# Kernel tuning notes

Hardware: AMD Instinct MI355X
Metric: run time of the kernel (lower is better)

## Reference

```python
import jax
import jax.numpy as jnp
from jax import lax

D_MODEL = 1024
BATCH = 32
SEQ = 2048
DEPTH = 2
DEC_BATCH = 32
DEC_SEQ = 32
PAST_LEN = 1024

CHUNK = 64
N_EVEN = (DEPTH + 1) // 2
N_ODD = DEPTH // 2
FOX_HEAD_DIM = 64
FOX_HEADS = D_MODEL // 128
FOX_WIDTH = FOX_HEADS * FOX_HEAD_DIM
FORGET_BIAS = 3.0
POOL_WINDOWS = (2, 4, 8, 16)
POOL_GROUPS = len(POOL_WINDOWS)
POOL_WIDTH = D_MODEL // 2
POOL_GROUP_DIM = POOL_WIDTH // POOL_GROUPS
POOL_HIST = max(POOL_WINDOWS) - 1
EVEN_IN = 3 * FOX_WIDTH + FOX_HEADS + POOL_WIDTH
MIX_WIDTH = FOX_WIDTH + POOL_WIDTH
SGU_CHUNK = 128
SGU_WIDTH = D_MODEL
SGU_GROUPS = 8
SGU_GROUP_DIM = SGU_WIDTH // SGU_GROUPS
D_FF = ((8 * D_MODEL // 3) + 255) // 256 * 256
Q_BLOCK = 128
EPS = 1e-6


def rms_norm(x, g):
    xf = x.astype(jnp.float32)
    y = xf * lax.rsqrt(jnp.mean(xf * xf, axis=-1, keepdims=True) + EPS)
    return (y * g.astype(jnp.float32)).astype(x.dtype)


def swiglu(h, w_in, w_down):
    gate, up = jnp.split(h @ w_in, 2, axis=-1)
    return (jax.nn.silu(gate) * up) @ w_down


def even_proj(h, w_in, b_f):
    B, T, _ = h.shape
    z = h @ w_in
    q = z[..., :FOX_WIDTH].reshape(B, T, FOX_HEADS, FOX_HEAD_DIM)
    k = z[..., FOX_WIDTH:2 * FOX_WIDTH].reshape(B, T, FOX_HEADS, FOX_HEAD_DIM)
    v = z[..., 2 * FOX_WIDTH:3 * FOX_WIDTH].reshape(B, T, FOX_HEADS, FOX_HEAD_DIM)
    f_logit = z[..., 3 * FOX_WIDTH:3 * FOX_WIDTH + FOX_HEADS] + b_f
    logf = jax.nn.log_sigmoid(f_logit.astype(jnp.float32))
    u = z[..., 3 * FOX_WIDTH + FOX_HEADS:]
    return q, k, v, logf, u


def fox_attend(q, cq, qpos, k, ck, kpos, v):
    s = jnp.einsum('bqhd,bkhd->bhqk', q, k).astype(jnp.float32) * (FOX_HEAD_DIM ** -0.5)
    s = s + jnp.transpose(cq, (0, 2, 1))[:, :, :, None] - jnp.transpose(ck, (0, 2, 1))[:, :, None, :]
    s = jnp.where(kpos[None, :] <= qpos[:, None], s, -jnp.inf)
    p = jax.nn.softmax(s, axis=-1)
    return jnp.einsum('bhqk,bkhd->bqhd', p.astype(v.dtype), v)


def fox_prompt(q, k, v, logf):
    B, S, H, Dh = q.shape
    c = jnp.cumsum(logf.astype(jnp.float32), axis=1)
    nb = S // Q_BLOCK
    pos = jnp.arange(S)
    qb = q.reshape(B, nb, Q_BLOCK, H, Dh).transpose(1, 0, 2, 3, 4)
    cb = c.reshape(B, nb, Q_BLOCK, H).transpose(1, 0, 2, 3)
    pb = pos.reshape(nb, Q_BLOCK)
    out = lax.map(lambda a: fox_attend(a[0], a[1], a[2], k, c, pos, v), (qb, cb, pb))
    return out.transpose(1, 0, 2, 3, 4).reshape(B, S, H * Dh)


def fox_sample(q, k, v, logf, k_past, v_past, logf_past):
    B, T, H, Dh = q.shape
    P = k_past.shape[1]
    k_all = jnp.concatenate([k_past, k], axis=1)
    v_all = jnp.concatenate([v_past, v], axis=1)
    c = jnp.cumsum(jnp.concatenate([logf_past.astype(jnp.float32), logf], axis=1), axis=1)
    kpos = jnp.arange(P + T)
    qpos = P + jnp.arange(T)
    out = fox_attend(q, c[:, P:], qpos, k_all, c, kpos, v_all)
    return out.reshape(B, T, H * Dh)


def pool_mix(u_ext, pos, w_grp, scale):
    B = u_ext.shape[0]
    T = pos.shape[0]
    uf = u_ext.astype(jnp.float32)
    cs = jnp.cumsum(jnp.pad(uf, ((0, 0), (1, 0), (0, 0))), axis=1)
    end = cs[:, POOL_HIST + 1:]
    u_new = uf[:, POOL_HIST:]
    outs = []
    for g, w in enumerate(POOL_WINDOWS):
        sl = slice(g * POOL_GROUP_DIM, (g + 1) * POOL_GROUP_DIM)
        win_sum = end[:, :, sl] - cs[:, POOL_HIST + 1 - w:POOL_HIST + 1 - w + T, sl]
        cnt = jnp.minimum(w, pos + 1).astype(jnp.float32)[None, :, None]
        outs.append(win_sum / cnt - u_new[:, :, sl])
    d = jnp.stack(outs, axis=2)
    y = jnp.einsum('btgc,gcd->btgd', d, w_grp.astype(jnp.float32)).reshape(B, T, POOL_WIDTH)
    return (y * scale.astype(jnp.float32)).astype(u_ext.dtype)


def sgu_mask(n):
    idx = jnp.arange(n) // CHUNK
    return idx[None, :] <= idx[:, None]


def sgu_proj(h, w_in, norm_g):
    zu, zv = jnp.split(jax.nn.gelu(h @ w_in), 2, axis=-1)
    return zu, rms_norm(zv, norm_g)


def sgu_prompt(zu, zv, w_s, b_s):
    B, S, _ = zu.shape
    n = S // SGU_CHUNK
    w = jnp.where(sgu_mask(SGU_CHUNK)[None], w_s, 0)
    vb = zv.reshape(B, n, SGU_CHUNK, SGU_GROUPS, SGU_GROUP_DIM)
    mix = jnp.einsum('gts,bnsgc->bntgc', w, vb) + b_s.T[:, :, None]
    return zu * mix.reshape(B, S, SGU_WIDTH)


def sgu_sample(zu, zv, w_s, b_s):
    B, T, _ = zu.shape
    w = jnp.where(sgu_mask(T)[None], w_s[:, :T, :T], 0)
    vb = zv.reshape(B, T, SGU_GROUPS, SGU_GROUP_DIM)
    mix = jnp.einsum('gts,bsgc->btgc', w, vb) + b_s[:, :T].T[:, :, None]
    return zu * mix.reshape(B, T, SGU_WIDTH)


def setup_inputs(seed: int = 0) -> dict:
    key = jax.random.key(seed)
    ks = jax.random.split(key, 20)
    f32 = jnp.float32

    def nrm(k, shape, scale):
        return jax.random.normal(k, shape, f32) * scale

    return {
        "x_prompt": nrm(ks[0], (BATCH, SEQ, D_MODEL), 1.0),
        "x_sample": nrm(ks[1], (DEC_BATCH, DEC_SEQ, D_MODEL), 1.0),
        "cache_k": nrm(ks[2], (N_EVEN, DEC_BATCH, PAST_LEN, FOX_HEADS, FOX_HEAD_DIM), 1.0),
        "cache_v": nrm(ks[3], (N_EVEN, DEC_BATCH, PAST_LEN, FOX_HEADS, FOX_HEAD_DIM), 1.0),
        "cache_logf": jax.nn.log_sigmoid(FORGET_BIAS + nrm(ks[4], (N_EVEN, DEC_BATCH, PAST_LEN, FOX_HEADS), 0.5)),
        "state_pool": nrm(ks[5], (N_EVEN, DEC_BATCH, POOL_HIST, POOL_WIDTH), 1.0),
        "norm_g": 1.0 + nrm(ks[6], (DEPTH, 3, D_MODEL), 0.05),
        "ffn_w_in": nrm(ks[7], (DEPTH, 2, D_MODEL, 2 * D_FF), D_MODEL ** -0.5),
        "ffn_w_down": nrm(ks[8], (DEPTH, 2, D_FF, D_MODEL), D_FF ** -0.5),
        "even_w_in": nrm(ks[9], (N_EVEN, D_MODEL, EVEN_IN), D_MODEL ** -0.5),
        "even_b_f": FORGET_BIAS + nrm(ks[10], (N_EVEN, FOX_HEADS), 0.5),
        "pool_w": nrm(ks[11], (N_EVEN, POOL_GROUPS, POOL_GROUP_DIM, POOL_GROUP_DIM), POOL_GROUP_DIM ** -0.5),
        "pool_scale": 1.0 + nrm(ks[12], (N_EVEN, POOL_WIDTH), 0.1),
        "even_w_out": nrm(ks[13], (N_EVEN, MIX_WIDTH, D_MODEL), MIX_WIDTH ** -0.5),
        "sgu_w_in": nrm(ks[14], (N_ODD, D_MODEL, 2 * SGU_WIDTH), D_MODEL ** -0.5),
        "sgu_norm_g": 1.0 + nrm(ks[15], (N_ODD, SGU_WIDTH), 0.05),
        "sgu_w_s": nrm(ks[16], (N_ODD, SGU_GROUPS, SGU_CHUNK, SGU_CHUNK), SGU_CHUNK ** -0.5),
        "sgu_b_s": 1.0 + nrm(ks[17], (N_ODD, SGU_GROUPS, SGU_CHUNK), 0.1),
        "sgu_w_out": nrm(ks[18], (N_ODD, SGU_WIDTH, D_MODEL), SGU_WIDTH ** -0.5),
        "final_g": 1.0 + nrm(ks[19], (D_MODEL,), 0.05),
    }


def reference(x_prompt, x_sample, cache_k, cache_v, cache_logf, state_pool, norm_g, ffn_w_in, ffn_w_down,
              even_w_in, even_b_f, pool_w, pool_scale, even_w_out, sgu_w_in, sgu_norm_g, sgu_w_s, sgu_b_s,
              sgu_w_out, final_g):
    xp, xs = x_prompt, x_sample
    B, S, _ = xp.shape
    Bs, T, _ = xs.shape
    P = cache_k.shape[2]
    pos_p = jnp.arange(S)
    pos_s = P + jnp.arange(T)
    kp_l, vp_l, fp_l, up_l = [], [], [], []
    ks_l, vs_l, fs_l, us_l, zs_l = [], [], [], [], []
    for l in range(DEPTH):
        xp = xp + 0.5 * swiglu(rms_norm(xp, norm_g[l, 0]), ffn_w_in[l, 0], ffn_w_down[l, 0])
        xs = xs + 0.5 * swiglu(rms_norm(xs, norm_g[l, 0]), ffn_w_in[l, 0], ffn_w_down[l, 0])
        hp = rms_norm(xp, norm_g[l, 1])
        hs = rms_norm(xs, norm_g[l, 1])
        if l % 2 == 0:
            e = l // 2
            q, k, v, lf, u = even_proj(hp, even_w_in[e], even_b_f[e])
            att = fox_prompt(q, k, v, lf)
            u_ext = jnp.concatenate([jnp.zeros((B, POOL_HIST, POOL_WIDTH), u.dtype), u], axis=1)
            pool = pool_mix(u_ext, pos_p, pool_w[e], pool_scale[e])
            xp = xp + jnp.concatenate([att, pool], axis=-1) @ even_w_out[e]
            kp_l.append(k); vp_l.append(v); fp_l.append(lf); up_l.append(u_ext[:, -POOL_HIST:])
            q, k, v, lf, u = even_proj(hs, even_w_in[e], even_b_f[e])
            att = fox_sample(q, k, v, lf, cache_k[e], cache_v[e], cache_logf[e])
            u_ext = jnp.concatenate([state_pool[e], u], axis=1)
            pool = pool_mix(u_ext, pos_s, pool_w[e], pool_scale[e])
            xs = xs + jnp.concatenate([att, pool], axis=-1) @ even_w_out[e]
            ks_l.append(k); vs_l.append(v); fs_l.append(lf); us_l.append(u_ext[:, -POOL_HIST:])
        else:
            o = l // 2
            zu, zv = sgu_proj(hp, sgu_w_in[o], sgu_norm_g[o])
            xp = xp + sgu_prompt(zu, zv, sgu_w_s[o], sgu_b_s[o]) @ sgu_w_out[o]
            zu, zv = sgu_proj(hs, sgu_w_in[o], sgu_norm_g[o])
            xs = xs + sgu_sample(zu, zv, sgu_w_s[o], sgu_b_s[o]) @ sgu_w_out[o]
            zs_l.append(zv)
        xp = xp + 0.5 * swiglu(rms_norm(xp, norm_g[l, 2]), ffn_w_in[l, 1], ffn_w_down[l, 1])
        xs = xs + 0.5 * swiglu(rms_norm(xs, norm_g[l, 2]), ffn_w_in[l, 1], ffn_w_down[l, 1])
    y_prompt = rms_norm(xp, final_g)
    y_sample = rms_norm(xs, final_g)
    return (y_prompt, y_sample, jnp.stack(kp_l), jnp.stack(vp_l), jnp.stack(fp_l), jnp.stack(up_l),
            jnp.stack(ks_l), jnp.stack(vs_l), jnp.stack(fs_l), jnp.stack(us_l), jnp.stack(zs_l))
```

## Files before the change

### kernel.hip

```cpp
#include <hip/hip_runtime.h>
#include <hip/hip_cooperative_groups.h>
#include <cstdio>
#include <cstdint>
namespace cg = cooperative_groups;

#define LAS __attribute__((address_space(3)))
typedef unsigned short bf16_t;
typedef short bf16x8 __attribute__((ext_vector_type(8)));
typedef float f32x4 __attribute__((ext_vector_type(4)));
typedef float f32x16 __attribute__((ext_vector_type(16)));
typedef unsigned u32x4 __attribute__((ext_vector_type(4)));
typedef unsigned u32x2 __attribute__((ext_vector_type(2)));

constexpr int DM = 1024, MP = 65536, MS = 1024, MT = MP + MS, DFF = 2816, NFF = 5632;
constexpr int SEQ = 2048, TS = 32, PAST = 1024;
constexpr float EPS = 1e-6f, LOG2E = 1.4426950408889634f, QSCALE = 0.125f * 1.4426950408889634f;
constexpr size_t OFF_Y = 0, OFF_KP = 68157440, OFF_VP = 101711872, OFF_FP = 135266304, OFF_PP = 135790592,
                 OFF_KS = 136036352, OFF_VS = 136560640, OFF_FS = 137084928, OFF_PS = 137093120, OFF_ZS = 137338880;
constexpr size_t WS_W1 = 0;
constexpr size_t WS_W2 = WS_W1 + (size_t)4 * NFF * DM * 2;
constexpr size_t WS_WEIN = WS_W2 + (size_t)4 * DM * DFF * 2;
constexpr size_t WS_WF = WS_WEIN + (size_t)2048 * DM * 2;
constexpr size_t WS_WEOUT = WS_WF + (size_t)16 * DM * 2;
constexpr size_t WS_WSIN = WS_WEOUT + (size_t)DM * DM * 2;
// ... 6 lines not shown
constexpr size_t WS_MIX = WS_XB + (size_t)MT * DM * 2;
constexpr size_t WS_R1 = WS_MIX + (size_t)MT * DM * 2;
constexpr size_t WS_BAR = WS_R1 + (size_t)MT * DFF * 2;
constexpr size_t WS_END = WS_BAR + 16384;
constexpr int LDS_BYTES = 147456;

struct Args {
    const float* in[20];
    float* out;
    unsigned char* ws;
};

typedef float f32x2_t __attribute__((ext_vector_type(2))); typedef __bf16 bf16x2_t __attribute__((ext_vector_type(2)));
__device__ __forceinline__ unsigned pk_bf16(float lo, float hi) { const f32x2_t v = {lo, hi}; const bf16x2_t b = __builtin_convertvector(v, bf16x2_t); return __builtin_bit_cast(unsigned, b); }
__device__ __forceinline__ int fresh_tid() { int t = threadIdx.x; asm volatile("" : "+v"(t)); return t; }
__device__ __forceinline__ float bf_lo(unsigned w) { return __uint_as_float(w << 16); }
__device__ __forceinline__ float bf_hi(unsigned w) { return __uint_as_float(w & 0xffff0000u); }
__device__ __forceinline__ float fexp2(float x) { return __builtin_amdgcn_exp2f(x); }
__device__ __forceinline__ float frcp(float x) { return __builtin_amdgcn_rcpf(x); }
__device__ __forceinline__ float wave_sum(float v) {
#pragma unroll
    for (int o = 1; o < 64; o <<= 1) v += __shfl_xor(v, o);
    return v;
}
__device__ __forceinline__ float row_rstd(const float* SS, int row) {
    const f32x4* p = (const f32x4*)(SS + (size_t)row * 16);
    const f32x4 a = p[0], b = p[1], c = p[2], d = p[3];
    const float s = ((a.x + a.y) + (a.z + a.w)) + ((b.x + b.y) + (b.z + b.w)) + ((c.x + c.y) + (c.z + c.w)) + ((d.x + d.y) + (d.z + d.w));
    return rsqrtf(s * (1.0f / 1024.0f) + EPS);
}
typedef float f32x2 __attribute__((ext_vector_type(2)));
__device__ __forceinline__ f32x2 swiglu2(f32x2 g, f32x2 u, float k1, float rs2) {
    const f32x2 a = g * k1; f32x2 e; e.x = fexp2(a.x); e.y = fexp2(a.y);
    const f32x2 d = e + 1.0f; f32x2 r; r.x = frcp(d.x); r.y = frcp(d.y);
    return (g * u) * (r * rs2);
}
__device__ __forceinline__ f32x2 gelu2(f32x2 x) {
    const f32x2 p = (x * x) * 0.044715f + 1.0f; const f32x2 a = (x * p) * (-LOG2E * 1.5957691216057308f);
    f32x2 e; e.x = fexp2(a.x); e.y = fexp2(a.y); const f32x2 d = e + 1.0f; f32x2 r; r.x = frcp(d.x); r.y = frcp(d.y);
    return x * r;
}
__device__ __forceinline__ float silu_mul(float g, float u) { return g * frcp(1.0f + fexp2(-LOG2E * g)) * u; }
__device__ __forceinline__ float gelu_tanh(float x) { const float t = x + 0.044715f * x * x * x; return x * frcp(1.0f + fexp2(-LOG2E * 1.5957691216057308f * t)); }

namespace pg8 {
#define PG8_LAS __attribute__((address_space(3)))
constexpr int BM = 256, BK = 64, HALF = 128, HTB = HALF * BK * 2, STAGE_BYTES = 8 * HTB, NXCD = 8, WGM = 8;
__host__ __device__ __forceinline__ int lds_byte(int r, int c) { const int st = (r >> 4) * 2 + (c >> 5), rr = r & 15, cc = c & 31, ob = rr * 64 + cc * 2; return st * 1024 + (ob ^ (((ob >> 9) & 1) << 5)); }
__host__ __device__ __forceinline__ void stage_rc(int b, int& R, int& C) { const int st = b / 1024, sb = b % 1024, swz = sb ^ (((sb >> 9) & 1) << 5); R = (st >> 1) * 16 + swz / 64; C = (st & 1) * 32 + (swz % 64) / 2; }
__host__ __device__ __forceinline__ int perm32(int rho) { const int n = rho >> 4, i = rho & 15; return 8 * (i >> 2) + 4 * n + (i & 3); }
struct Unit { int pm, pn; };
struct Gemm { const bf16_t* A; const bf16_t* Bt; int M, N, K; };
struct StaticOrder {
    int nM, nN, nwg, G, c;
    __host__ __device__ void init(int M, int N, int G_, int c_) { nM = M / BM; nN = N / BM; nwg = nM * nN; G = G_; c = c_; }
    __host__ __device__ bool next(int i, Unit& u) const {
        const long L = (long)i * G + c; if (L >= nwg) return false;
        int wgid = (int)L; { const int q = nwg / NXCD, r = nwg % NXCD, xcd = wgid % NXCD, off = wgid / NXCD; wgid = (xcd < r ? xcd * (q + 1) : r * (q + 1) + (xcd - r) * q) + off; }
        const int nig = WGM * nN, gid = wgid / nig, fm = gid * WGM, gsz = (nM - fm) < WGM ? (nM - fm) : WGM;
        u.pm = fm + ((wgid % nig) % gsz); u.pn = (wgid % nig) / gsz; return true;
    }
    __device__ __forceinline__ void a_ready(const Unit&) const {}
    __device__ __forceinline__ void done(const Unit&) const {}
};
template <class Epi, class Sched, bool ALIGN_EPI = false, bool SP2 = false>
__device__ __forceinline__ void gemm_phase(PG8_LAS unsigned char* lds, const Gemm g, const Sched& S, const Epi& E) {
    const int tid = fresh_tid(), wid = __builtin_amdgcn_readfirstlane(tid >> 6), lane = tid & 63, wr = wid >> 2, wc = wid & 3, fr = lane & 15, fq = lane >> 4;
    const int K = g.K, nt = K / BK;
    unsigned voffA[2], voffB[2];
#pragma unroll
    for (int i = 0; i < 2; ++i) { int R, C; stage_rc(tid * 16 + i * 8192, R, C); const int Rb = Epi::PERM ? ((R & ~31) + perm32(R & 31)) : R;
        voffA[i] = (unsigned)(R * K + C) * 2u; voffB[i] = (unsigned)(Rb * K + C) * 2u; }
    const size_t kstep = (size_t)(BK * 2);
    const size_t hstep = (size_t)HALF * K * 2;
    const size_t tstep = 2 * hstep;
    const unsigned ldsw = (unsigned)wid * 1024u;
    const int aoff = lds_byte(wr * 64 + fr, fq * 8), boff = lds_byte(wc * 32 + fr, fq * 8);
#define PG8_SA(b, h) (((b) * 2 + (h)) * HTB)
#define PG8_SB(b, h) ((4 + (b) * 2 + (h)) * HTB)
#define PG8_STAGE(bufoff, gbase, voff) do { _Pragma("unroll") for (int _i = 0; _i < 2; ++_i) \
        __builtin_amdgcn_global_load_lds((const unsigned*)((const char*)(gbase) + (voff)[_i]), (PG8_LAS unsigned*)(lds + (bufoff) + ldsw + _i * 8192), 16, 0, 0); } while (0)
#define PG8_LDA(dst, b, h) do { _Pragma("unroll") for (int m = 0; m < 4; ++m) _Pragma("unroll") for (int k = 0; k < 2; ++k) dst[m][k] = *(const PG8_LAS bf16x8*)(lds + PG8_SA(b, h) + aoff + m * 2048 + k * 1024); } while (0)
#define PG8_LDB(dst, b, h) do { _Pragma("unroll") for (int n = 0; n < 2; ++n) _Pragma("unroll") for (int k = 0; k < 2; ++k) dst[n][k] = *(const PG8_LAS bf16x8*)(lds + PG8_SB(b, h) + boff + n * 2048 + k * 1024); } while (0)
#define PG8_MMA(ai, bj, At, Bt) do { __builtin_amdgcn_s_setprio(1); _Pragma("unroll") for (int m = 0; m < 4; ++m) _Pragma("unroll") for (int n = 0; n < 2; ++n) _Pragma("unroll") for (int k = 0; k < 2; ++k) \
        acc[ai][bj][m][n] = __builtin_amdgcn_mfma_f32_16x16x32_bf16(Bt[n][k], At[m][k], acc[ai][bj][m][n], 0, 0, 0); __builtin_amdgcn_s_setprio(0); } while (0)
#define PG8_WAIT_V(n) asm volatile("s_waitcnt vmcnt(" #n ")" ::: "memory")
#define PG8_WAIT_L(n) asm volatile("s_waitcnt lgkmcnt(" #n ")" ::: "memory")
#define PG8_BAR __builtin_amdgcn_s_barrier()
#define PG8_SCHED __builtin_amdgcn_sched_barrier(0)
    PG8_LAS float* rsl = (PG8_LAS float*)(lds + STAGE_BYTES);
    f32x4 rq0, rq1, rq2, rq3;
#define PG8_RS_ISSUE(U) do { if (Epi::RS && tid < 256) { const f32x4* _p = (const f32x4*)(E.SS + (size_t)((U).pm * BM + tid) * 16); rq0 = _p[0]; rq1 = _p[1]; rq2 = _p[2]; rq3 = _p[3]; } } while (0)
#define PG8_RS_COMMIT(PAR) do { if (Epi::RS && tid < 256) { const float _s = (((rq0.x + rq0.y) + (rq0.z + rq0.w)) + ((rq1.x + rq1.y) + (rq1.z + rq1.w))) + (((rq2.x + rq2.y) + (rq2.z + rq2.w)) + ((rq3.x + rq3.y) + (rq3.z + rq3.w))); \
        rsl[(PAR) * 256 + tid] = rsqrtf(_s * (1.0f / 1024.0f) + 1e-6f); } } while (0)
    Unit cur, nxt; int ui = 0;
    if (!S.next(0, cur)) return;
    PG8_RS_ISSUE(cur); PG8_RS_COMMIT(0);
    f32x4 acc[2][2][4][2];
#pragma unroll
    for (int a = 0; a < 2; ++a)
#pragma unroll
        for (int b = 0; b < 2; ++b)
#pragma unroll
            for (int m = 0; m < 4; ++m)
#pragma unroll
                for (int n = 0; n < 2; ++n) acc[a][b][m][n] = (f32x4){0.f, 0.f, 0.f, 0.f};
    bf16x8 At[4][2], B0[2][2], B1[2][2];
    const char* cA = (const char*)g.A + (size_t)cur.pm * tstep; const char* cB = (const char*)g.Bt + (size_t)cur.pn * tstep;
    S.a_ready(cur);
    if constexpr (SP2) {
        PG8_STAGE(PG8_SB(0, 0), cB, voffB); PG8_STAGE(PG8_SB(0, 1), cB + hstep, voffB); PG8_STAGE(PG8_SA(0, 0), cA, voffA); PG8_STAGE(PG8_SA(0, 1), cA + hstep, voffA);
        if (wr == 1) PG8_BAR;
        PG8_WAIT_V(2); PG8_BAR;
// ... 153 lines not shown
                for (int bj = 0; bj < 2; ++bj) wv[m][bj] = *(const u32x4*)(XB + (size_t)(row0 + ai * HALF + m * 16) * DM + colb + bj * HALF);
            asm volatile("" : "+v"(wv[0][0]), "+v"(wv[0][1]), "+v"(wv[1][0]), "+v"(wv[1][1]), "+v"(wv[2][0]), "+v"(wv[2][1]), "+v"(wv[3][0]), "+v"(wv[3][1]) :: "memory");
#pragma unroll
            for (int m = 0; m < 4; ++m) {
                const int row = row0 + ai * HALF + m * 16;
                float ss = 0.f;
#pragma unroll
                for (int bj = 0; bj < 2; ++bj) {
                    const u32x4 wq = wv[m][bj];
                    const f32x4 b0 = (f32x4){bf_lo(wq.x), bf_hi(wq.x), bf_lo(wq.y), bf_hi(wq.y)}, b1 = (f32x4){bf_lo(wq.z), bf_hi(wq.z), bf_lo(wq.w), bf_hi(wq.w)};
                    const f32x4 x0 = b0 + acc[ai][bj][m][0] * alpha, x1 = b1 + acc[ai][bj][m][1] * alpha;
                    u32x4 w; w.x = pk_bf16(x0[0], x0[1]); w.y = pk_bf16(x0[2], x0[3]); w.z = pk_bf16(x1[0], x1[1]); w.w = pk_bf16(x1[2], x1[3]);
                    *(u32x4*)(XB + (size_t)row * DM + colb + bj * HALF) = w;
                    ss += (x0[0] * x0[0] + x0[1] * x0[1]) + (x0[2] * x0[2] + x0[3] * x0[3]) + (x1[0] * x1[0] + x1[1] * x1[1]) + (x1[2] * x1[2] + x1[3] * x1[3]);
                }
                ss += __shfl_xor(ss, 16); ss += __shfl_xor(ss, 32);
                if (fq == 0) SS[(size_t)row * 16 + u.pn * 4 + wc] = ss;
            }
        }
    }
};
struct EpiProjEven {
    static constexpr bool PERM = true, RS = true;
    bf16_t* QKVU; const float* SS; float* out;
    __device__ __forceinline__ void operator()(const f32x4 (&acc)[2][2][4][2], const Unit& u, int wr, int wc, int fr, int fq, const PG8_LAS float* rsl) const {
        const int sec = u.pn >> 1; const bool samp = u.pm >= 256;
        const int row0 = u.pm * BM + wr * 64 + fr; const int colb = u.pn * BM + wc * 32 + 8 * fq;
        float* o32 = nullptr;
        if (sec == 1) o32 = out + (samp ? OFF_KS : OFF_KP); else if (sec == 2) o32 = out + (samp ? OFF_VS : OFF_VP);
        float* opool = out + (samp ? OFF_PS : OFF_PP);
        const float qs = (sec == 0) ? QSCALE : 1.0f;
        float rsv[2][4];
#pragma unroll
        for (int ai = 0; ai < 2; ++ai)
#pragma unroll
            for (int m = 0; m < 4; ++m) rsv[ai][m] = rsl[ai * HALF + wr * 64 + m * 16 + fr];
#pragma unroll
        for (int ai = 0; ai < 2; ++ai)
#pragma unroll
            for (int m = 0; m < 4; ++m) {
                const int row = row0 + ai * HALF + m * 16; const float rs = rsv[ai][m] * qs;
                const int orow = samp ? row - MP : row;
                bool poolrow = false; int prow = 0;
                if (sec == 3) {
                    if (!samp) { const int t = row & 2047; poolrow = t >= 2033; prow = (row >> 11) * 15 + t - 2033; }
                    else { const int rr = row - MP, t = rr & 31; poolrow = t >= 17; prow = (rr >> 5) * 15 + t - 17; }
                }
#pragma unroll
                for (int bj = 0; bj < 2; ++bj) {
                    const int col = colb + bj * HALF;
                    const f32x4 v0 = acc[ai][bj][m][0] * rs, v1 = acc[ai][bj][m][1] * rs;
                    u32x4 w; w.x = pk_bf16(v0[0], v0[1]); w.y = pk_bf16(v0[2], v0[3]); w.z = pk_bf16(v1[0], v1[1]); w.w = pk_bf16(v1[2], v1[3]);
                    *(u32x4*)(QKVU + (size_t)row * 2048 + col) = w;
                    if (o32) { float* p = o32 + (size_t)orow * 512 + (col & 511); *(f32x4*)p = v0; *(f32x4*)(p + 4) = v1; }
                    if (poolrow) { float* p = opool + (size_t)prow * 512 + (col & 511); *(f32x4*)p = v0; *(f32x4*)(p + 4) = v1; }
                }
            }
    }
};
struct EpiSguProj {
    static constexpr bool PERM = true, RS = true;
    bf16_t* ZUV; const float* SS; float* SS2;
    __device__ __forceinline__ void operator()(const f32x4 (&acc)[2][2][4][2], const Unit& u, int wr, int wc, int fr, int fq, const PG8_LAS float* rsl) const {
        const int row0 = u.pm * BM + wr * 64 + fr; const int colb = u.pn * BM + wc * 32 + 8 * fq;
        const bool isv = u.pn >= 4;
        float rsv[2][4];
#pragma unroll
        for (int ai = 0; ai < 2; ++ai)
#pragma unroll
            for (int m = 0; m < 4; ++m) rsv[ai][m] = rsl[ai * HALF + wr * 64 + m * 16 + fr];
#pragma unroll
        for (int ai = 0; ai < 2; ++ai)
#pragma unroll
            for (int m = 0; m < 4; ++m) {
                const int row = row0 + ai * HALF + m * 16; const float rs = rsv[ai][m];
                float ss = 0.f;
#pragma unroll
                for (int bj = 0; bj < 2; ++bj) {
                    const int col = colb + bj * HALF;
                    f32x4 v0 = acc[ai][bj][m][0] * rs, v1 = acc[ai][bj][m][1] * rs;
                    { const f32x2 a0 = gelu2((f32x2){v0[0], v0[1]}), a1 = gelu2((f32x2){v0[2], v0[3]}), a2 = gelu2((f32x2){v1[0], v1[1]}), a3 = gelu2((f32x2){v1[2], v1[3]});
                      v0 = (f32x4){a0.x, a0.y, a1.x, a1.y}; v1 = (f32x4){a2.x, a2.y, a3.x, a3.y}; }
                    u32x4 w; w.x = pk_bf16(v0[0], v0[1]); w.y = pk_bf16(v0[2], v0[3]); w.z = pk_bf16(v1[0], v1[1]); w.w = pk_bf16(v1[2], v1[3]);
                    *(u32x4*)(ZUV + (size_t)row * 2048 + col) = w;
                    ss += (v0[0] * v0[0] + v0[1] * v0[1]) + (v0[2] * v0[2] + v0[3] * v0[3]) + (v1[0] * v1[0] + v1[1] * v1[1]) + (v1[2] * v1[2] + v1[3] * v1[3]);
                }
                if (isv) { ss += __shfl_xor(ss, 16); ss += __shfl_xor(ss, 32); if (fq == 0) SS2[(size_t)row * 16 + (u.pn - 4) * 4 + wc] = ss; }
            }
    }
};
}

__device__ __forceinline__ void p0_tr_item(const float* W, int ldw, int k0, int src_col0, bf16_t* WT, int K, int dst_row0, const float* gk, const float* sn, LAS float* scr, int lane) {
    const int c = lane & 7;
    f32x4 wq[8]; f32x4 ga = (f32x4){1.f, 1.f, 1.f, 1.f}, gb = ga;
    const float* wp = W + (size_t)(k0 + (lane >> 5)) * ldw + src_col0 + (lane & 31);
#pragma unroll
    for (int i = 0; i < 32; ++i) wq[i >> 2][i & 3] = wp[(size_t)(2 * i) * ldw];
    if (gk) { ga = *(const f32x4*)(gk + k0 + 8 * c); gb = *(const f32x4*)(gk + k0 + 8 * c + 4); }
    asm volatile("" : "+v"(wq[0]), "+v"(wq[1]), "+v"(wq[2]), "+v"(wq[3]), "+v"(wq[4]), "+v"(wq[5]), "+v"(wq[6]), "+v"(wq[7]), "+v"(ga), "+v"(gb) :: "memory");
#pragma unroll
    for (int i = 0; i < 32; ++i) scr[(2 * i + (lane >> 5)) * 33 + (lane & 31)] = wq[i >> 2][i & 3];
    asm volatile("s_waitcnt lgkmcnt(0)" ::: "memory");
#pragma unroll
    for (int j = 0; j < 4; ++j) { const int n = (lane >> 3) + 8 * j; const LAS float* sp = scr + (8 * c) * 33 + n; const float sc = sn ? sn[n] : 1.0f;
        u32x4 o; o.x = pk_bf16(sp[0 * 33] * ga.x * sc, sp[1 * 33] * ga.y * sc); o.y = pk_bf16(sp[2 * 33] * ga.z * sc, sp[3 * 33] * ga.w * sc);
        o.z = pk_bf16(sp[4 * 33] * gb.x * sc, sp[5 * 33] * gb.y * sc); o.w = pk_bf16(sp[6 * 33] * gb.z * sc, sp[7 * 33] * gb.w * sc);
        *(u32x4*)(WT + (size_t)(dst_row0 + n) * K + k0 + 8 * c) = o; }
    asm volatile("s_waitcnt lgkmcnt(0)" ::: "memory");
}

__device__ __forceinline__ void p0_phase(const Args& a, LAS unsigned char* lds) {
    const int tid = fresh_tid(), lane = tid & 63, wid = __builtin_amdgcn_readfirstlane(tid >> 6);
    const int gw = blockIdx.x * 8 + wid, NGW = gridDim.x * 8;
    unsigned char* ws = a.ws;
    LAS float* scr = (LAS float*)(lds + wid * 8704);
    const float* norm_g = a.in[6];
    for (int it = gw; it < 20000; it += NGW) {
        const float* W; int ldw, k0, sc0, K, dr0; bf16_t* WT; const float* gk = nullptr; const float* sn = nullptr;
        int r = it;
        if (r < 11264) { const int mi = r / 2816; r -= mi * 2816; const int kb = r / 176, nb = r % 176, n0 = nb * 32, pn = n0 >> 8, bj = (n0 >> 7) & 1, jj = n0 & 127;
            W = a.in[7] + (size_t)mi * DM * NFF; ldw = NFF; k0 = kb * 64; sc0 = bj * DFF + pn * 128 + jj; WT = (bf16_t*)(ws + WS_W1) + (size_t)mi * NFF * DM; K = DM; dr0 = n0;
            gk = norm_g + ((mi >> 1) * 3 + ((mi & 1) ? 2 : 0)) * DM; }
        else if ((r -= 11264) < 5632) { const int mi = r / 1408; r -= mi * 1408; const int kb = r / 32, nb = r % 32;
            W = a.in[8] + (size_t)mi * DFF * DM; ldw = DM; k0 = kb * 64; sc0 = nb * 32; WT = (bf16_t*)(ws + WS_W2) + (size_t)mi * DM * DFF; K = DFF; dr0 = nb * 32; }
        else if ((r -= 5632) < 1024) { const int kb = r / 64, nb = r % 64, n0 = nb * 32;
            W = a.in[9]; ldw = 2056; k0 = kb * 64; sc0 = n0 < 1536 ? n0 : n0 + 8; WT = (bf16_t*)(ws + WS_WEIN); K = DM; dr0 = n0; gk = norm_g + 1 * DM; }
        else if ((r -= 1024) < 512) { const int kb = r / 32, nb = r % 32;
            W = a.in[13]; ldw = DM; k0 = kb * 64; sc0 = nb * 32; WT = (bf16_t*)(ws + WS_WEOUT); K = DM; dr0 = nb * 32; }
        else if ((r -= 512) < 1024) { const int kb = r / 64, nb = r % 64;
            W = a.in[14]; ldw = 2048; k0 = kb * 64; sc0 = nb * 32; WT = (bf16_t*)(ws + WS_WSIN); K = DM; dr0 = nb * 32; gk = norm_g + 4 * DM; }
        else if ((r -= 1024) < 512) { const int kb = r / 32, nb = r % 32;
            W = a.in[18]; ldw = DM; k0 = kb * 64; sc0 = nb * 32; WT = (bf16_t*)(ws + WS_WSOUT); K = DM; dr0 = nb * 32; }
        else { r -= 512; const int g = r >> 3, kb = (r >> 2) & 1, nb = r & 3;
            W = a.in[11] + (size_t)g * 128 * 128; ldw = 128; k0 = kb * 64; sc0 = nb * 32; WT = (bf16_t*)(ws + WS_POOLWT) + (size_t)g * 128 * 128; K = 128; dr0 = nb * 32; sn = a.in[12] + g * 128 + nb * 32; }
        p0_tr_item(W, ldw, k0, sc0, WT, K, dr0, gk, sn, scr, lane);
    }
    const int gt = blockIdx.x * 512 + tid, NGT = gridDim.x * 512;
    { bf16_t* WF = (bf16_t*)(ws + WS_WF); const float* W = a.in[9];
      for (int idx = gt; idx < 16 * DM; idx += NGT) { const int rr = idx >> 10, k = idx & 1023; const float v = rr < 8 ? W[(size_t)k * 2056 + 1536 + rr] * norm_g[DM + k] : 0.f; WF[idx] = (bf16_t)(pk_bf16(v, 0.f) & 0xffffu); } }
    { bf16_t* SW = (bf16_t*)(ws + WS_SGUW); const float* W = a.in[16];
      for (int idx = gt; idx < 8 * 128 * 128; idx += NGT) { const int t = (idx >> 7) & 127, s = idx & 127; const float v = ((s >> 6) <= (t >> 6)) ? W[idx] : 0.f; SW[idx] = (bf16_t)(pk_bf16(v, 0.f) & 0xffffu); } }
    bf16_t* XB = (bf16_t*)(ws + WS_XB); float* SS = (float*)(ws + WS_SS);
    for (int row0 = gw; row0 < MT; row0 += 4 * NGW) {
        f32x4 v[4][4];
#pragma unroll
        for (int i = 0; i < 4; ++i) { const int row = min(row0 + i * NGW, MT - 1); const float* xr = row < MP ? a.in[0] + (size_t)row * DM : a.in[1] + (size_t)(row - MP) * DM;
#pragma unroll
            for (int j = 0; j < 4; ++j) v[i][j] = *(const f32x4*)(xr + (lane + 64 * j) * 4); }
        asm volatile("" : "+v"(v[0][0]), "+v"(v[0][1]), "+v"(v[0][2]), "+v"(v[0][3]), "+v"(v[1][0]), "+v"(v[1][1]), "+v"(v[1][2]), "+v"(v[1][3]),
                     "+v"(v[2][0]), "+v"(v[2][1]), "+v"(v[2][2]), "+v"(v[2][3]), "+v"(v[3][0]), "+v"(v[3][1]), "+v"(v[3][2]), "+v"(v[3][3]) :: "memory");
#pragma unroll
        for (int i = 0; i < 4; ++i) { const int row = row0 + i * NGW; if (row < MT) { float sq = 0.f;
#pragma unroll
            for (int j = 0; j < 4; ++j) { sq += (v[i][j].x * v[i][j].x + v[i][j].y * v[i][j].y) + (v[i][j].z * v[i][j].z + v[i][j].w * v[i][j].w);
                u32x2 w; w.x = pk_bf16(v[i][j].x, v[i][j].y); w.y = pk_bf16(v[i][j].z, v[i][j].w); *(u32x2*)(XB + (size_t)row * DM + (lane + 64 * j) * 4) = w; }
            sq = wave_sum(sq);
            if (lane < 16) SS[(size_t)row * 16 + lane] = lane == 0 ? sq : 0.f; } }
    }
}

__device__ __forceinline__ void f_unit(int tile, const bf16_t* XB, const bf16_t* WF, const float* SS, const float* bf, float* out) {
    const int tid = fresh_tid(), lane = tid & 63, wid = __builtin_amdgcn_readfirstlane(tid >> 6), fr = lane & 15, fq = lane >> 4;
#pragma unroll 1
    for (int mf = 0; mf < 2; ++mf) {
        const int rowb = tile * 256 + wid * 32 + mf * 16;
        const bf16_t* ap = XB + (size_t)(rowb + fr) * DM + fq * 8; const bf16_t* bp = WF + (size_t)fr * DM + fq * 8;
        f32x4 acc = (f32x4){0.f, 0.f, 0.f, 0.f};
#pragma unroll 1
        for (int kb = 0; kb < 4; ++kb) {
            bf16x8 av[8], bv[8];
#pragma unroll
            for (int uu = 0; uu < 8; ++uu) { av[uu] = *(const bf16x8*)(ap + (kb * 8 + uu) * 32); bv[uu] = *(const bf16x8*)(bp + (kb * 8 + uu) * 32); }
            asm volatile("" : "+v"(av[0]), "+v"(av[1]), "+v"(av[2]), "+v"(av[3]), "+v"(av[4]), "+v"(av[5]), "+v"(av[6]), "+v"(av[7]),
                         "+v"(bv[0]), "+v"(bv[1]), "+v"(bv[2]), "+v"(bv[3]), "+v"(bv[4]), "+v"(bv[5]), "+v"(bv[6]), "+v"(bv[7]) :: "memory");
#pragma unroll
            for (int uu = 0; uu < 8; ++uu) acc = __builtin_amdgcn_mfma_f32_16x16x32_bf16(bv[uu], av[uu], acc, 0, 0, 0);
        }
        const int row = rowb + fr;
        if (fq < 2) {
            const float rs = row_rstd(SS, row); f32x4 o;
#pragma unroll
            for (int e = 0; e < 4; ++e) { const float z = acc[e] * rs + bf[4 * fq + e]; o[e] = fminf(z, 0.f) - log1pf(__expf(-fabsf(z))); }
            float* p = row < MP ? out + OFF_FP + (size_t)row * 8 + 4 * fq : out + OFF_FS + (size_t)(row - MP) * 8 + 4 * fq;
            *(f32x4*)p = o;
        }
    }
}

constexpr int AT_C2 = 0, AT_K = 8448, AT_KB = 64 * 144, AT_VT = AT_K + 2 * AT_KB, AT_VB = 64 * 136, AT_WT = AT_VT + 2 * AT_VB;
__device__ __forceinline__ int crow(int r, int hi) { return (r & 3) + 8 * (r >> 2) + 4 * hi; }

__device__ __forceinline__ void scan2048(float v0, float v1, float v2, float v3, LAS unsigned char* lds) {
    const int tid = fresh_tid(), lane = tid & 63, wid = tid >> 6;
    LAS float* c2s = (LAS float*)(lds + AT_C2); LAS float* wt = (LAS float*)(lds + AT_WT);
    const float a0 = v0, a1 = a0 + v1, a2 = a1 + v2, a3 = a2 + v3;
    float x = a3;
#pragma unroll
    for (int off = 1; off < 64; off <<= 1) { const float y = __shfl_up(x, off); if (lane >= off) x += y; }
    if (lane == 63) wt[wid] = x;
    __syncthreads();
    float pre = x - a3;
// ... 392 lines not shown
    bf16_t* W1 = (bf16_t*)(ws + WS_W1); bf16_t* W2 = (bf16_t*)(ws + WS_W2);
    bf16_t* XB = (bf16_t*)(ws + WS_XB); bf16_t* MIX = (bf16_t*)(ws + WS_MIX); bf16_t* R1 = (bf16_t*)(ws + WS_R1);
    float* SS = (float*)(ws + WS_SS); float* SS2 = (float*)(ws + WS_SS2);
    float* X = out + OFF_Y;

    unsigned* bar = (unsigned*)(ws + WS_BAR);
    if (threadIdx.x == 0) { volatile LAS unsigned* st = (volatile LAS unsigned*)(lds + LDS_XB); const unsigned x = xb_xcc_id(); st[0] = 0u; st[1] = 0u; st[2] = x; (void)xb_add(&bar[XB_XCNT(x)], 1u); }
    grid.sync();
    p0_phase(a, lds);
    gsync(bar, lds);

    for (int s = 0; s < 4; ++s) {
        const int l = s >> 1, j = s & 1;
        if (j == 1) {
            if (l == 0) {
                { pg8::Gemm g{XB, (const bf16_t*)(ws + WS_WEIN), MT, 2048, DM}; pg8::StaticOrder S; S.init(MT, 2048, G, bx);
                  pg8::EpiProjEven E{R1, SS, out};
                  pg8::gemm_phase<pg8::EpiProjEven, pg8::StaticOrder, true, true>(lds, g, S, E); }
                for (int i = (G == 256 ? bx - 32 : bx + G); i >= 0 && i < MT / 256; i += (G == 256 ? 224 : G)) f_unit(i, XB, (const bf16_t*)(ws + WS_WF), SS, a.in[10], out);
                gsync(bar, lds);
                for (int bh = bx; bh < 256; bh += G) {
                    const int b = bh >> 3, h = bh & 7;
                    { const float* lf = out + OFF_FP + (size_t)b * SEQ * 8 + h; const int t = 4 * fresh_tid();
                      scan2048(lf[(size_t)(t + 0) * 8], lf[(size_t)(t + 1) * 8], lf[(size_t)(t + 2) * 8], lf[(size_t)(t + 3) * 8], lds); }
                    for (int qb = 7; qb >= 0; --qb) {
                        AttnJob J; J.Qrow0 = R1 + (size_t)(b * SEQ + qb * 256) * 2048 + h * 64; J.Orow0 = MIX + (size_t)(b * SEQ + qb * 256) * DM + h * 64;
                        J.nqw = 8; J.qpos0 = qb * 256; J.NT = 4 * (qb + 1); J.mode = 0; J.Kb = R1 + (size_t)(b * SEQ) * 2048 + 512 + h * 64; J.cK = nullptr; J.cV = nullptr;
                        attn_unit(J, lds);
                    }
                }
                for (int bh = bx; bh < 256; bh += G) {
                    const int b = bh >> 3, h = bh & 7;
                    { const float* cf = a.in[4] + (size_t)b * PAST * 8 + h; const float* nf = out + OFF_FS + (size_t)b * TS * 8 + h; float v[4]; const int tid = fresh_tid();
#pragma unroll
                      for (int e = 0; e < 4; ++e) { const int t = 4 * tid + e; v[e] = t < PAST ? cf[(size_t)t * 8] : (t < PAST + TS ? nf[(size_t)(t - PAST) * 8] : 0.f); }
                      scan2048(v[0], v[1], v[2], v[3], lds); }
                    AttnJob J; J.Qrow0 = R1 + (size_t)(MP + b * TS) * 2048 + h * 64; J.Orow0 = MIX + (size_t)(MP + b * TS) * DM + h * 64;
                    J.nqw = 1; J.qpos0 = PAST; J.NT = 17; J.mode = 1; J.Kb = R1 + (size_t)(MP + b * TS) * 2048 + 512 + h * 64;
                    J.cK = a.in[2] + (size_t)b * PAST * 512 + h * 64; J.cV = a.in[3] + (size_t)b * PAST * 512 + h * 64;
                    attn_unit(J, lds);
                }
                for (int u = bx; u < 520 * 4; u += G) pool_unit(u >> 2, u & 3, R1, a.in[5], (const bf16_t*)(ws + WS_POOLWT), MIX, lds);
                gsync(bar, lds);
                { pg8::Gemm g{MIX, (const bf16_t*)(ws + WS_WEOUT), MP, DM, DM}; pg8::StaticOrder S; S.init(MP, DM, G, bx);
                  pg8::EpiResidual E{nullptr, nullptr, XB, SS, 1.0f, 0};
                  pg8::gemm_phase<pg8::EpiResidual, pg8::StaticOrder, true, true>(lds, g, S, E); }
                sres_phase(MIX, (const bf16_t*)(ws + WS_WEOUT), DM, nullptr, XB, SS, 1.0f, 0, lds);
                gsync(bar, lds);
            } else {
                { pg8::Gemm g{XB, (const bf16_t*)(ws + WS_WSIN), MT, 2048, DM}; pg8::StaticOrder S; S.init(MT, 2048, G, bx);
                  pg8::EpiSguProj E{R1, SS, SS2};
                  pg8::gemm_phase<pg8::EpiSguProj, pg8::StaticOrder, true, true>(lds, g, S, E); }
                gsync(bar, lds);
                for (int u = bx; u < 512 * 8; u += G) sgu_unit(u >> 3, u & 7, R1, SS2, a.in[15], (const bf16_t*)(ws + WS_SGUW), a.in[17], MIX, lds);
                for (int u = bx; u < 32 * 8; u += G) sgu_sample_unit(u >> 3, u & 7, R1, SS2, a.in[15], a.in[16], a.in[17], MIX, out + OFF_ZS, lds);
                gsync(bar, lds);
                { pg8::Gemm g{MIX, (const bf16_t*)(ws + WS_WSOUT), MP, DM, DM}; pg8::StaticOrder S; S.init(MP, DM, G, bx);
                  pg8::EpiResidual E{nullptr, nullptr, XB, SS, 1.0f, 0};
                  pg8::gemm_phase<pg8::EpiResidual, pg8::StaticOrder, true, true>(lds, g, S, E); }
                sres_phase(MIX, (const bf16_t*)(ws + WS_WSOUT), DM, nullptr, XB, SS, 1.0f, 0, lds);
                gsync(bar, lds);
            }
        }
        { pg8::Gemm g{XB, W1 + (size_t)s * NFF * DM, MT, NFF, DM}; pg8::StaticOrder S; S.init(MT, NFF, G, bx);
          pg8::EpiSwiGLU E{R1, SS};
          pg8::gemm_phase<pg8::EpiSwiGLU, pg8::StaticOrder, true, true>(lds, g, S, E); }
        gsync(bar, lds);
        { pg8::Gemm g{R1, W2 + (size_t)s * DM * DFF, MP, DM, DFF}; pg8::StaticOrder S; S.init(MP, DM, G, bx);
          pg8::EpiResidual E{a.in[0], a.in[1], XB, SS, 0.5f, s == 0 ? 1 : 0};
          pg8::gemm_phase<pg8::EpiResidual, pg8::StaticOrder, true, true>(lds, g, S, E); }
        sres_phase(R1, W2 + (size_t)s * DM * DFF, DFF, a.in[1], XB, SS, 0.5f, s == 0 ? 1 : 0, lds);
        gsync(bar, lds);
    }
    {
        const int tid = fresh_tid(), lane = tid & 63, wid = __builtin_amdgcn_readfirstlane(tid >> 6);
        const int gw = bx * 8 + wid, NGW = G * 8; const float* fg = a.in[19];
        f32x4 gv[4];
#pragma unroll
        for (int jx = 0; jx < 4; ++jx) gv[jx] = *(const f32x4*)(fg + (lane + 64 * jx) * 4);
        for (int row0 = gw; row0 < MT; row0 += 4 * NGW) {
            u32x2 w[4][4];
#pragma unroll
            for (int i = 0; i < 4; ++i) { const int row = min(row0 + i * NGW, MT - 1);
#pragma unroll
                for (int jx = 0; jx < 4; ++jx) w[i][jx] = *(const u32x2*)(XB + (size_t)row * DM + (lane + 64 * jx) * 4); }
            asm volatile("" : "+v"(w[0][0]), "+v"(w[0][1]), "+v"(w[0][2]), "+v"(w[0][3]), "+v"(w[1][0]), "+v"(w[1][1]), "+v"(w[1][2]), "+v"(w[1][3]),
                         "+v"(w[2][0]), "+v"(w[2][1]), "+v"(w[2][2]), "+v"(w[2][3]), "+v"(w[3][0]), "+v"(w[3][1]), "+v"(w[3][2]), "+v"(w[3][3]) :: "memory");
#pragma unroll
            for (int i = 0; i < 4; ++i) { const int row = row0 + i * NGW; if (row < MT) { f32x4 v[4]; float ss = 0.f;
#pragma unroll
                for (int jx = 0; jx < 4; ++jx) { v[jx] = (f32x4){bf_lo(w[i][jx].x), bf_hi(w[i][jx].x), bf_lo(w[i][jx].y), bf_hi(w[i][jx].y)};
                    ss += (v[jx].x * v[jx].x + v[jx].y * v[jx].y) + (v[jx].z * v[jx].z + v[jx].w * v[jx].w); }
                ss = wave_sum(ss); const float r = rsqrtf(ss * (1.0f / 1024.0f) + EPS); float* yr = X + (size_t)row * DM;
#pragma unroll
                for (int jx = 0; jx < 4; ++jx) *(f32x4*)(yr + (lane + 64 * jx) * 4) = v[jx] * r * gv[jx]; } }
        }
    }
}

extern "C" void kernel_launch(void* const* d_in, const int* in_sizes, int n_in, void* d_out, int out_size, void* d_ws, size_t ws_size, hipStream_t stream) {
    static int grid = 0;
    if (grid == 0) {
        if (n_in != 20 || ws_size < WS_END) { fprintf(stderr, "kernel_launch: unexpected inputs (n_in %d, ws %zu, need %zu)\n", n_in, ws_size, (size_t)WS_END); grid = -1; return; }
        int dev = 0, cus = 0, per_cu = 0;
        hipGetDevice(&dev);
        hipDeviceGetAttribute(&cus, hipDeviceAttributeMultiprocessorCount, dev);
        if (hipFuncSetAttribute((const void*)fwd_megakernel, hipFuncAttributeMaxDynamicSharedMemorySize, LDS_BYTES) != hipSuccess) { fprintf(stderr, "kernel_launch: hipFuncSetAttribute failed\n"); grid = -1; return; }
        if (hipOccupancyMaxActiveBlocksPerMultiprocessor(&per_cu, (const void*)fwd_megakernel, 512, LDS_BYTES) != hipSuccess || per_cu < 1) { fprintf(stderr, "kernel_launch: occupancy query gives %d\n", per_cu); per_cu = 1; }
        (void)hipGetLastError();
        grid = cus * per_cu;
    }
    if (grid < 0) return;
    if (hipMemsetAsync((char*)d_ws + WS_BAR, 0, 16384, stream) != hipSuccess) { fprintf(stderr, "kernel_launch: memset failed\n"); return; }
    Args a{};
    for (int i = 0; i < 20; ++i) a.in[i] = (const float*)d_in[i];
    a.out = (float*)d_out; a.ws = (unsigned char*)d_ws;
    void* args[] = {&a};
    hipError_t e = hipLaunchCooperativeKernel((const void*)fwd_megakernel, dim3(grid), dim3(512), args, LDS_BYTES, stream);
    if (e != hipSuccess) fprintf(stderr, "cooperative launch failed: %s (grid %d)\n", hipGetErrorString(e), grid);
}
```

Measured before the change: 6.238 ms.

## Defer weight transposes into idle GEMM slack, reverse tile order, use nontemporal streaming

Splits the weight-transpose prologue into two modes. On a 256-block grid only the first-layer weights are transposed up front, and the rest is done by blocks 88+ that sit idle after the first SwiGLU GEMM. It also reverses the M order of the down-projection GEMM and of the SGU unit loop, so the tiles written last by the previous phase are read first while still in L2. Streaming-only fp32 outputs and input reads become nontemporal to avoid polluting cache. The deferred transposes are only correct if those weights are not needed before the barrier, and they depend on a grid of exactly 256 blocks.

```diff
diff --git a/kernel.hip b/kernel.hip
--- a/kernel.hip
+++ b/kernel.hip
@@ -82,13 +82,13 @@
 struct Unit { int pm, pn; };
 struct Gemm { const bf16_t* A; const bf16_t* Bt; int M, N, K; };
 struct StaticOrder {
-    int nM, nN, nwg, G, c;
-    __host__ __device__ void init(int M, int N, int G_, int c_) { nM = M / BM; nN = N / BM; nwg = nM * nN; G = G_; c = c_; }
+    int nM, nN, nwg, G, c, rev;
+    __host__ __device__ void init(int M, int N, int G_, int c_) { nM = M / BM; nN = N / BM; nwg = nM * nN; G = G_; c = c_; rev = 0; }
     __host__ __device__ bool next(int i, Unit& u) const {
         const long L = (long)i * G + c; if (L >= nwg) return false;
         int wgid = (int)L; { const int q = nwg / NXCD, r = nwg % NXCD, xcd = wgid % NXCD, off = wgid / NXCD; wgid = (xcd < r ? xcd * (q + 1) : r * (q + 1) + (xcd - r) * q) + off; }
         const int nig = WGM * nN, gid = wgid / nig, fm = gid * WGM, gsz = (nM - fm) < WGM ? (nM - fm) : WGM;
-        u.pm = fm + ((wgid % nig) % gsz); u.pn = (wgid % nig) / gsz; return true;
+        u.pm = fm + ((wgid % nig) % gsz); u.pn = (wgid % nig) / gsz; if (rev) u.pm = nM - 1 - u.pm; return true;
     }
     __device__ __forceinline__ void a_ready(const Unit&) const {}
     __device__ __forceinline__ void done(const Unit&) const {}
@@ -348,7 +348,7 @@
                     const f32x4 v0 = acc[ai][bj][m][0] * rs, v1 = acc[ai][bj][m][1] * rs;
                     u32x4 w; w.x = pk_bf16(v0[0], v0[1]); w.y = pk_bf16(v0[2], v0[3]); w.z = pk_bf16(v1[0], v1[1]); w.w = pk_bf16(v1[2], v1[3]);
                     *(u32x4*)(QKVU + (size_t)row * 2048 + col) = w;
-                    if (o32) { float* p = o32 + (size_t)orow * 512 + (col & 511); *(f32x4*)p = v0; *(f32x4*)(p + 4) = v1; }
+                    if (o32) { float* p = o32 + (size_t)orow * 512 + (col & 511); __builtin_nontemporal_store(v0, (f32x4*)p); __builtin_nontemporal_store(v1, (f32x4*)(p + 4)); }
                     if (poolrow) { float* p = opool + (size_t)prow * 512 + (col & 511); *(f32x4*)p = v0; *(f32x4*)(p + 4) = v1; }
                 }
             }
@@ -406,15 +406,17 @@
     asm volatile("s_waitcnt lgkmcnt(0)" ::: "memory");
 }
 
-__device__ __forceinline__ void p0_phase(const Args& a, LAS unsigned char* lds) {
+__device__ __forceinline__ void p0_weight_items(const Args& a, LAS unsigned char* lds, int mode_lo, int mode_hi, int worker, int nworkers) {
     const int tid = fresh_tid(), lane = tid & 63, wid = __builtin_amdgcn_readfirstlane(tid >> 6);
-    const int gw = blockIdx.x * 8 + wid, NGW = gridDim.x * 8;
     unsigned char* ws = a.ws;
     LAS float* scr = (LAS float*)(lds + wid * 8704);
     const float* norm_g = a.in[6];
-    for (int it = gw; it < 20000; it += NGW) {
+    for (int mode = mode_lo; mode < mode_hi; ++mode)
+    for (int ix = worker; ix < (mode == 0 ? 5792 : 14208); ix += nworkers) {
         const float* W; int ldw, k0, sc0, K, dr0; bf16_t* WT; const float* gk = nullptr; const float* sn = nullptr;
-        int r = it;
+        int r;
+        if (mode == 0) r = ix < 2816 ? ix : (ix < 4224 ? 11264 + (ix - 2816) : (ix < 5760 ? 16896 + (ix - 4224) : 19968 + (ix - 5760)));
+        else r = ix < 8448 ? 2816 + ix : (ix < 12672 ? 12672 + (ix - 8448) : 18432 + (ix - 12672));
         if (r < 11264) { const int mi = r / 2816; r -= mi * 2816; const int kb = r / 176, nb = r % 176, n0 = nb * 32, pn = n0 >> 8, bj = (n0 >> 7) & 1, jj = n0 & 127;
             W = a.in[7] + (size_t)mi * DM * NFF; ldw = NFF; k0 = kb * 64; sc0 = bj * DFF + pn * 128 + jj; WT = (bf16_t*)(ws + WS_W1) + (size_t)mi * NFF * DM; K = DM; dr0 = n0;
             gk = norm_g + ((mi >> 1) * 3 + ((mi & 1) ? 2 : 0)) * DM; }
@@ -432,6 +434,14 @@
             W = a.in[11] + (size_t)g * 128 * 128; ldw = 128; k0 = kb * 64; sc0 = nb * 32; WT = (bf16_t*)(ws + WS_POOLWT) + (size_t)g * 128 * 128; K = 128; dr0 = nb * 32; sn = a.in[12] + g * 128 + nb * 32; }
         p0_tr_item(W, ldw, k0, sc0, WT, K, dr0, gk, sn, scr, lane);
     }
+}
+
+__device__ __forceinline__ void p0_phase(const Args& a, LAS unsigned char* lds) {
+    const int tid = fresh_tid(), lane = tid & 63, wid = __builtin_amdgcn_readfirstlane(tid >> 6);
+    const int gw = blockIdx.x * 8 + wid, NGW = gridDim.x * 8;
+    unsigned char* ws = a.ws;
+    const float* norm_g = a.in[6];
+    p0_weight_items(a, lds, 0, gridDim.x == 256 ? 1 : 2, gw, NGW);
     const int gt = blockIdx.x * 512 + tid, NGT = gridDim.x * 512;
     { bf16_t* WF = (bf16_t*)(ws + WS_WF); const float* W = a.in[9];
       for (int idx = gt; idx < 16 * DM; idx += NGT) { const int rr = idx >> 10, k = idx & 1023; const float v = rr < 8 ? W[(size_t)k * 2056 + 1536 + rr] * norm_g[DM + k] : 0.f; WF[idx] = (bf16_t)(pk_bf16(v, 0.f) & 0xffffu); } }
@@ -443,7 +453,7 @@
 #pragma unroll
         for (int i = 0; i < 4; ++i) { const int row = min(row0 + i * NGW, MT - 1); const float* xr = row < MP ? a.in[0] + (size_t)row * DM : a.in[1] + (size_t)(row - MP) * DM;
 #pragma unroll
-            for (int j = 0; j < 4; ++j) v[i][j] = *(const f32x4*)(xr + (lane + 64 * j) * 4); }
+            for (int j = 0; j < 4; ++j) v[i][j] = __builtin_nontemporal_load((const f32x4*)(xr + (lane + 64 * j) * 4)); }
         asm volatile("" : "+v"(v[0][0]), "+v"(v[0][1]), "+v"(v[0][2]), "+v"(v[0][3]), "+v"(v[1][0]), "+v"(v[1][1]), "+v"(v[1][2]), "+v"(v[1][3]),
                      "+v"(v[2][0]), "+v"(v[2][1]), "+v"(v[2][2]), "+v"(v[2][3]), "+v"(v[3][0]), "+v"(v[3][1]), "+v"(v[3][2]), "+v"(v[3][3]) :: "memory");
 #pragma unroll
@@ -942,7 +952,7 @@
                   pg8::EpiSguProj E{R1, SS, SS2};
                   pg8::gemm_phase<pg8::EpiSguProj, pg8::StaticOrder, true, true>(lds, g, S, E); }
                 gsync(bar, lds);
-                for (int u = bx; u < 512 * 8; u += G) sgu_unit(u >> 3, u & 7, R1, SS2, a.in[15], (const bf16_t*)(ws + WS_SGUW), a.in[17], MIX, lds);
+                for (int u = bx; u < 512 * 8; u += G) sgu_unit(511 - (u >> 3), u & 7, R1, SS2, a.in[15], (const bf16_t*)(ws + WS_SGUW), a.in[17], MIX, lds);
                 for (int u = bx; u < 32 * 8; u += G) sgu_sample_unit(u >> 3, u & 7, R1, SS2, a.in[15], a.in[16], a.in[17], MIX, out + OFF_ZS, lds);
                 gsync(bar, lds);
                 { pg8::Gemm g{MIX, (const bf16_t*)(ws + WS_WSOUT), MP, DM, DM}; pg8::StaticOrder S; S.init(MP, DM, G, bx);
@@ -955,8 +965,10 @@
         { pg8::Gemm g{XB, W1 + (size_t)s * NFF * DM, MT, NFF, DM}; pg8::StaticOrder S; S.init(MT, NFF, G, bx);
           pg8::EpiSwiGLU E{R1, SS};
           pg8::gemm_phase<pg8::EpiSwiGLU, pg8::StaticOrder, true, true>(lds, g, S, E); }
+        if (s == 0 && G == 256 && bx >= 88)
+            p0_weight_items(a, lds, 1, 2, (bx - 88) * 8 + __builtin_amdgcn_readfirstlane(fresh_tid() >> 6), 168 * 8);
         gsync(bar, lds);
-        { pg8::Gemm g{R1, W2 + (size_t)s * DM * DFF, MP, DM, DFF}; pg8::StaticOrder S; S.init(MP, DM, G, bx);
+        { pg8::Gemm g{R1, W2 + (size_t)s * DM * DFF, MP, DM, DFF}; pg8::StaticOrder S; S.init(MP, DM, G, bx); S.rev = 1;
           pg8::EpiResidual E{a.in[0], a.in[1], XB, SS, 0.5f, s == 0 ? 1 : 0};
           pg8::gemm_phase<pg8::EpiResidual, pg8::StaticOrder, true, true>(lds, g, S, E); }
         sres_phase(R1, W2 + (size_t)s * DM * DFF, DFF, a.in[1], XB, SS, 0.5f, s == 0 ? 1 : 0, lds);
@@ -983,7 +995,7 @@
                     ss += (v[jx].x * v[jx].x + v[jx].y * v[jx].y) + (v[jx].z * v[jx].z + v[jx].w * v[jx].w); }
                 ss = wave_sum(ss); const float r = rsqrtf(ss * (1.0f / 1024.0f) + EPS); float* yr = X + (size_t)row * DM;
 #pragma unroll
-                for (int jx = 0; jx < 4; ++jx) *(f32x4*)(yr + (lane + 64 * jx) * 4) = v[jx] * r * gv[jx]; } }
+                for (int jx = 0; jx < 4; ++jx) __builtin_nontemporal_store(v[jx] * r * gv[jx], (f32x4*)(yr + (lane + 64 * jx) * 4)); } }
         }
     }
 }
```

Measured after the change: 6.170 ms, median of 2. No clear change (-1.1%).
